# Optimization experiments

Measured on AMD Instinct MI355X. Metric: run time of the kernel, lower is better.

The kernel has to match this reference:

```python
"""Hybrid decoder layer with two parallel causal token mixers on one RMS-normalised input.
Branch A: dilated sliding-window attention (LongNet-style mixture of dilations (128,1),(512,4),(2048,16)) with a shared T5 relative-position bias.
Branch B: chunkwise-parallel mLSTM matrix memory (xLSTM).
Both branches come from one combined input projection, each has a SiLU gate path, each is projected to D_MODEL,
merged by per-channel sigmoid gates, then one output projection, residual add, final RMSNorm.
Input x: (BATCH, SEQ, D_MODEL) float32. Output: (BATCH, SEQ, D_MODEL).
"""
import math
import jax
import jax.numpy as jnp
from jax import lax

D_MODEL = 1024
BATCH = 8
SEQ = 4096
DEPTH = 1

A_HEADS = 16
A_HEAD_DIM = 64
A_WIDTH = A_HEADS * A_HEAD_DIM
DILATED_PATTERNS = ((128, 1), (512, 4), (2048, 16))
N_BUCKETS = 32
MAX_EXACT = N_BUCKETS // 2
MAX_DISTANCE = 2048
M_HEADS = 4
M_WIDTH = 2 * D_MODEL
M_HEAD_DIM = M_WIDTH // M_HEADS
CONV_K = 4
QKV_BLOCK = 4
CHUNK = 64
EPS = 1e-6
N_IN = 4 * A_WIDTH + 3 * M_WIDTH + 2 * D_MODEL
SPLIT_POINTS = (A_WIDTH, 2 * A_WIDTH, 3 * A_WIDTH, 4 * A_WIDTH, 4 * A_WIDTH + M_WIDTH, 4 * A_WIDTH + 2 * M_WIDTH, 4 * A_WIDTH + 3 * M_WIDTH)


def rmsnorm(x, g):
    xf = x.astype(jnp.float32)
    y = xf * lax.rsqrt(jnp.mean(xf * xf, axis=-1, keepdims=True) + EPS)
    return (y * g.astype(jnp.float32)).astype(x.dtype)


def t5_bucket(dist):
    large = MAX_EXACT + (jnp.log(jnp.maximum(dist, MAX_EXACT).astype(jnp.float32) / MAX_EXACT)
                         / math.log(MAX_DISTANCE / MAX_EXACT) * (N_BUCKETS - MAX_EXACT)).astype(jnp.int32)
    return jnp.where(dist < MAX_EXACT, dist, jnp.minimum(large, N_BUCKETS - 1))


def dilated_band_attention(q, k, v, rel_bias, window, dilation):
    '''Query t attends to t, t-d, t-2d, ..., t-window. Keys are gathered by stride d
    (residue-major reshape), giving a band of window//d steps on each stride-d subsequence.
    Returns per-position output (B,S,H,dh), row max (B,S,H) and softmax denominator (B,S,H).'''
    B, S, H, dh = q.shape
    band = window // dilation
    span = band * dilation
    s_pad = -(-S // span) * span
    L = s_pad // dilation
    nb = L // band

    def to_blocks(t):
        t = jnp.pad(t, ((0, 0), (0, s_pad - S), (0, 0), (0, 0)))
        t = t.reshape(B, L, dilation, H, dh).transpose(0, 2, 3, 1, 4)
        return t.reshape(B, dilation, H, nb, band, dh)

    def with_prev(t):
        prev = jnp.pad(t, ((0, 0), (0, 0), (0, 0), (1, 0), (0, 0), (0, 0)))[:, :, :, :-1]
        return jnp.concatenate([prev, t], axis=4)

    qb = to_blocks(q)
    kc = with_prev(to_blocks(k))
    vc = with_prev(to_blocks(v))
    logits = jnp.einsum('brhnqc,brhnkc->brhnqk', qb, kc, preferred_element_type=jnp.float32) * (dh ** -0.5)
    qi = jnp.arange(band)[:, None]
    kj = jnp.arange(2 * band)[None, :]
    delta = qi + band - kj
    bias = rel_bias.astype(jnp.float32)[t5_bucket(jnp.clip(delta, 0, band) * dilation)]
    bias = jnp.transpose(bias, (2, 0, 1))[:, None]
    key_pos = jnp.arange(nb)[:, None, None] * band + kj[None] - band
    valid = (delta >= 0) & (delta <= band) & (key_pos >= 0)
    logits = jnp.where(valid, logits + bias, -jnp.inf)
    m = jnp.max(logits, axis=-1)
    p = jnp.exp(logits - m[..., None])
    s = jnp.sum(p, axis=-1)
    o = jnp.einsum('brhnqk,brhnkc->brhnqc', p, vc.astype(jnp.float32)) / s[..., None]

    def from_blocks(t):
        t = t.reshape((B, dilation, H, L) + t.shape[5:])
        t = jnp.moveaxis(t, 3, 1)
        return t.reshape((B, s_pad, H) + t.shape[4:])[:, :S]

    return from_blocks(o), from_blocks(m), from_blocks(s)


def dilated_attention(q, k, v, rel_bias):
    B, S, H, dh = q.shape
    outs = [dilated_band_attention(q, k, v, rel_bias, w, d) for (w, d) in DILATED_PATTERNS]
    o = jnp.stack([t[0] for t in outs])
    m = jnp.stack([t[1] for t in outs])
    s = jnp.stack([t[2] for t in outs])
    wgt = jnp.exp(m - jnp.max(m, axis=0, keepdims=True)) * s
    out = jnp.sum(wgt[..., None] * o, axis=0) / jnp.sum(wgt, axis=0)[..., None]
    return out.reshape(B, S, H * dh)


def causal_depthwise_conv(x, w, b):
    S = x.shape[1]
    xp = jnp.pad(x, ((0, 0), (CONV_K - 1, 0), (0, 0)))
    y = b
    for tap in range(CONV_K):
        y = y + xp[:, tap:tap + S] * w[tap]
    return y


def block_diag_proj(x, w):
    B, S, C = x.shape
    return jnp.einsum('bsgi,gio->bsgo', x.reshape(B, S, C // QKV_BLOCK, QKV_BLOCK), w).reshape(B, S, C)


def mlstm_chunkwise(q, k, v, li, lf):
    '''Stabilised mLSTM: C_t = f_t C_{t-1} + i_t v_t k_t^T, n_t = f_t n_{t-1} + i_t k_t,
    h_t = (C_t q_t) / max(|n_t . q_t|, 1), i_t = exp(li_t), f_t = exp(lf_t), running-max stabiliser m.
    q, k, v: (B,S,H,dh); li, lf: (B,S,H). Returns (B,S,H,dh) float32.'''
    B, S, H, dh = q.shape
    nc = S // CHUNK

    def chunks(t):
        t = t.astype(jnp.float32).reshape((B, nc, CHUNK, H) + t.shape[3:])
        return jnp.moveaxis(jnp.moveaxis(t, 1, 0), 3, 2)

    qc, kc, vc = chunks(q), chunks(k) * (dh ** -0.5), chunks(v)
    lic, lfc = chunks(li), chunks(lf)
    tril = jnp.tril(jnp.ones((CHUNK, CHUNK), dtype=bool))

    def step(carry, xs):
        C, n, m = carry
        qt, kt, vt, it, ft = xs
        b = jnp.cumsum(ft, axis=-1)
        g = b[..., -1]
        D = jnp.where(tril, b[..., :, None] - b[..., None, :] + it[..., None, :], -jnp.inf)
        inter = b + m[..., None]
        m_t = jnp.maximum(inter, jnp.max(D, axis=-1))
        qk = jnp.einsum('bhtd,bhsd->bhts', qt, kt) * jnp.exp(D - m_t[..., None])
        w_inter = jnp.exp(inter - m_t)
        num = w_inter[..., None] * jnp.einsum('bhtd,bhde->bhte', qt, C) + jnp.einsum('bhts,bhse->bhte', qk, vt)
        den = w_inter * jnp.einsum('bhtd,bhd->bht', qt, n) + jnp.sum(qk, axis=-1)
        h = num / jnp.maximum(jnp.abs(den), jnp.exp(-m_t))[..., None]
        to_end = g[..., None] - b + it
        m_new = jnp.maximum(g + m, jnp.max(to_end, axis=-1))
        w_s = jnp.exp(to_end - m_new[..., None])
        decay = jnp.exp(g + m - m_new)
        C_new = decay[..., None, None] * C + jnp.einsum('bhsd,bhse->bhde', kt * w_s[..., None], vt)
        n_new = decay[..., None] * n + jnp.einsum('bhs,bhsd->bhd', w_s, kt)
        return (C_new, n_new, m_new), h

    init = (jnp.zeros((B, H, dh, dh), jnp.float32), jnp.zeros((B, H, dh), jnp.float32), jnp.zeros((B, H), jnp.float32))
    _, h = lax.scan(step, init, (qc, kc, vc, lic, lfc))
    return jnp.transpose(h, (1, 0, 3, 2, 4)).reshape(B, S, H, dh)


def mlstm_branch(x_m, z_m, o_m, conv_w, conv_b, wq, wk, wv, w_if, b_if, head_norm_g, skip):
    B, S, _ = x_m.shape
    x_c = jax.nn.silu(causal_depthwise_conv(x_m, conv_w, conv_b))
    q = block_diag_proj(x_c, wq)
    k = block_diag_proj(x_c, wk)
    v = block_diag_proj(x_m, wv)
    gate_pre = (jnp.concatenate([q, k, v], axis=-1) @ w_if + b_if).astype(jnp.float32)
    li = gate_pre[..., :M_HEADS]
    lf = jax.nn.log_sigmoid(gate_pre[..., M_HEADS:])
    heads = lambda t: t.reshape(B, S, M_HEADS, M_HEAD_DIM)
    h = mlstm_chunkwise(heads(q), heads(k), heads(v), li, lf)
    h = jax.nn.sigmoid(heads(o_m).astype(jnp.float32)) * h
    mu = jnp.mean(h, axis=-1, keepdims=True)
    var = jnp.mean(jnp.square(h - mu), axis=-1, keepdims=True)
    h = (h - mu) * lax.rsqrt(var + EPS) * head_norm_g.astype(jnp.float32).reshape(M_HEADS, M_HEAD_DIM)
    h = h.reshape(B, S, M_WIDTH) + skip * x_c
    return h * jax.nn.silu(z_m)


def setup_inputs(seed: int = 0) -> dict:
    key = jax.random.key(seed)
    ks = jax.random.split(key, 20)
    nrm = lambda k, shape, scale: jax.random.normal(k, shape, jnp.float32) * scale
    n_blocks = M_WIDTH // QKV_BLOCK
    x = nrm(ks[0], (BATCH, SEQ, D_MODEL), 1.0)
    norm_in_g = 1.0 + nrm(ks[1], (DEPTH, D_MODEL), 0.02)
    w_in = nrm(ks[2], (DEPTH, D_MODEL, N_IN), D_MODEL ** -0.5)
    gate_b = nrm(ks[3], (DEPTH, 2 * D_MODEL), 0.01)
    conv_w = nrm(ks[4], (DEPTH, CONV_K, M_WIDTH), CONV_K ** -0.5)
    conv_b = nrm(ks[5], (DEPTH, M_WIDTH), 0.01)
    wq_m = nrm(ks[6], (DEPTH, n_blocks, QKV_BLOCK, QKV_BLOCK), QKV_BLOCK ** -0.5)
    wk_m = nrm(ks[7], (DEPTH, n_blocks, QKV_BLOCK, QKV_BLOCK), QKV_BLOCK ** -0.5)
    wv_m = nrm(ks[8], (DEPTH, n_blocks, QKV_BLOCK, QKV_BLOCK), QKV_BLOCK ** -0.5)
    w_if = nrm(ks[9], (DEPTH, 3 * M_WIDTH, 2 * M_HEADS), (3 * M_WIDTH) ** -0.5)
    b_if = jnp.concatenate([nrm(ks[10], (DEPTH, M_HEADS), 0.1),
                            jnp.linspace(3.0, 6.0, M_HEADS)[None] + nrm(ks[11], (DEPTH, M_HEADS), 0.01)], axis=-1)
    head_norm_g = 1.0 + nrm(ks[12], (DEPTH, M_WIDTH), 0.02)
    skip_m = 1.0 + nrm(ks[13], (DEPTH, M_WIDTH), 0.02)
    w_pa = nrm(ks[14], (DEPTH, A_WIDTH, D_MODEL), A_WIDTH ** -0.5)
    w_pb = nrm(ks[15], (DEPTH, M_WIDTH, D_MODEL), M_WIDTH ** -0.5)
    w_out = nrm(ks[16], (DEPTH, D_MODEL, D_MODEL), D_MODEL ** -0.5)
    rel_bias = nrm(ks[17], (N_BUCKETS, A_HEADS), 0.3)
    norm_out_g = 1.0 + nrm(ks[18], (D_MODEL,), 0.02)
    return {'x': x, 'norm_in_g': norm_in_g, 'w_in': w_in, 'gate_b': gate_b, 'conv_w': conv_w, 'conv_b': conv_b,
            'wq_m': wq_m, 'wk_m': wk_m, 'wv_m': wv_m, 'w_if': w_if, 'b_if': b_if, 'head_norm_g': head_norm_g,
            'skip_m': skip_m, 'w_pa': w_pa, 'w_pb': w_pb, 'w_out': w_out, 'rel_bias': rel_bias, 'norm_out_g': norm_out_g}


def reference(x, norm_in_g, w_in, gate_b, conv_w, conv_b, wq_m, wk_m, wv_m, w_if, b_if, head_norm_g,
              skip_m, w_pa, w_pb, w_out, rel_bias, norm_out_g):
    B, S, _ = x.shape
    h = x
    for layer in range(DEPTH):
        xn = rmsnorm(h, norm_in_g[layer])
        proj = xn @ w_in[layer]
        q_a, k_a, v_a, z_a, x_m, z_m, o_m, gates = jnp.split(proj, SPLIT_POINTS, axis=-1)
        to_heads = lambda t: t.reshape(B, S, A_HEADS, A_HEAD_DIM)
        y_a = dilated_attention(to_heads(q_a), to_heads(k_a), to_heads(v_a), rel_bias)
        y_a = (y_a * jax.nn.silu(z_a)) @ w_pa[layer]
        y_m = mlstm_branch(x_m, z_m, o_m, conv_w[layer], conv_b[layer], wq_m[layer], wk_m[layer], wv_m[layer],
                           w_if[layer], b_if[layer], head_norm_g[layer], skip_m[layer]) @ w_pb[layer]
        g = jax.nn.sigmoid(gates.astype(jnp.float32) + gate_b[layer])
        g_a, g_m = jnp.split(g, 2, axis=-1)
        merged = g_a * y_a + g_m * y_m
        h = h + (merged @ w_out[layer]).astype(h.dtype)
    return rmsnorm(h, norm_out_g)
```

## Files before the change

### kernel.hip

```cpp
#define MK_ONE_LAUNCH 1
#include <hip/hip_runtime.h>
#include <hip/hip_cooperative_groups.h>
#include <cstdio>
#include <cstdint>
namespace cg = cooperative_groups;
#define LAS __attribute__((address_space(3)))
#define GAS __attribute__((address_space(1)))
typedef unsigned short bf16;
typedef unsigned v4u __attribute__((ext_vector_type(4)));
typedef unsigned v2u __attribute__((ext_vector_type(2)));
typedef float f32x4 __attribute__((ext_vector_type(4)));
typedef float f32x16 __attribute__((ext_vector_type(16)));
typedef short bf16x8 __attribute__((ext_vector_type(8)));
typedef short s16x4 __attribute__((ext_vector_type(4)));
typedef float f32x2_t __attribute__((ext_vector_type(2)));
typedef __bf16 bf16x2_t __attribute__((ext_vector_type(2)));

constexpr int NWAVES = 8, NTHR = 512;
constexpr int BATCH = 8, SEQ = 4096, DM = 1024, MTOK = BATCH * SEQ;
constexpr int AH = 16, AHD = 64, AW = 1024;
constexpr int MH = 4, MHD = 512, MW = 2048;
constexpr int NIN = 12288;
constexpr int C_QA = 0, C_KA = 1024, C_VA = 2048, C_ZA = 3072, C_XM = 4096, C_ZM = 6144, C_OM = 8192, C_G = 10240;
constexpr int CHUNK = 64, NCHUNK = SEQ / CHUNK;
constexpr float EPS = 1e-6f;
constexpr float LOG2E = 1.4426950408889634f;
constexpr float QSCALE = 0.125f * 1.4426950408889634f;

constexpr size_t MiB = 1u << 20;
constexpr size_t WS_CTL = 0;
constexpr size_t WS_WIN = 1 * MiB;
constexpr size_t WS_WPA = 25 * MiB;
constexpr size_t WS_WPB = 27 * MiB;
constexpr size_t WS_WOUT = 31 * MiB;
constexpr size_t WS_TAB = 33 * MiB;
constexpr size_t WS_GP = 34 * MiB;
constexpr size_t WS_SCAL = 38 * MiB;
constexpr size_t WS_HALO = 40 * MiB;
constexpr size_t WS_ST = 34 * MiB;
constexpr size_t WS_XN = 46 * MiB;
constexpr size_t WS_R0 = 110 * MiB;
constexpr size_t WS_R1 = 238 * MiB;
constexpr size_t WS_R2 = 366 * MiB;
constexpr size_t WS_S = 494 * MiB;
constexpr size_t WS_END = 512 * MiB;
constexpr size_t WS_QA = 238 * MiB, WS_KA = 302 * MiB, WS_VA = 366 * MiB;
constexpr size_t WS_O1 = 430 * MiB;
constexpr size_t WS_A1 = 238 * MiB;
constexpr size_t WS_G = 302 * MiB;
constexpr size_t WS_MRG = 430 * MiB;
constexpr int TAB_WC = 0;
constexpr int TAB_WM = 2048 * 8;
constexpr int TAB_G = 2 * 2048 * 8;
constexpr int TAB_BIAS = TAB_G + 512 * 16;
constexpr int TAB_END = TAB_BIAS + 3 * 16 * 132;

__device__ const unsigned char BUCKET[3][132] = {
 {0,1,2,3,4,5,6,7,8,9,10,11,12,13,14,15,16,16,16,16,16,16,17,17,17,17,17,17,17,17,18,18,18,18,18,18,18,18,18,18,19,19,19,19,19,19,19,19,19,19,19,19,19,19,20,20,20,20,20,20,20,20,20,20,20,20,20,20,20,20,20,20,20,21,21,21,21,21,21,21,21,21,21,21,21,21,21,21,21,21,21,21,21,21,21,21,21,21,21,22,22,22,22,22,22,22,22,22,22,22,22,22,22,22,22,22,22,22,22,22,22,22,22,22,22,22,22,22,22,0,0,0},
 {0,4,8,12,16,16,17,17,18,18,19,19,19,19,20,20,20,20,20,21,21,21,21,21,21,22,22,22,22,22,22,22,22,22,23,23,23,23,23,23,23,23,23,23,23,23,24,24,24,24,24,24,24,24,24,24,24,24,24,24,24,24,25,25,25,25,25,25,25,25,25,25,25,25,25,25,25,25,25,25,25,25,25,26,26,26,26,26,26,26,26,26,26,26,26,26,26,26,26,26,26,26,26,26,26,26,26,26,26,26,26,26,26,27,27,27,27,27,27,27,27,27,27,27,27,27,27,27,27,0,0,0},
 {0,16,18,19,20,21,21,22,22,23,23,23,24,24,24,24,25,25,25,25,25,26,26,26,26,26,26,26,26,27,27,27,27,27,27,27,27,27,27,28,28,28,28,28,28,28,28,28,28,28,28,28,29,29,29,29,29,29,29,29,29,29,29,29,29,29,29,29,29,29,30,30,30,30,30,30,30,30,30,30,30,30,30,30,30,30,30,30,30,30,30,30,30,30,30,31,31,31,31,31,31,31,31,31,31,31,31,31,31,31,31,31,31,31,31,31,31,31,31,31,31,31,31,31,31,31,31,31,31,0,0,0}};

#define DI __device__ __forceinline__
DI unsigned pk2(float lo, float hi) { f32x2_t v = {lo, hi}; bf16x2_t b = __builtin_convertvector(v, bf16x2_t); return __builtin_bit_cast(unsigned, b); }
DI float bflo(unsigned u) { return __uint_as_float(u << 16); }
DI float bfhi(unsigned u) { return __uint_as_float(u & 0xffff0000u); }
DI float sigmoidf_(float x) { return 1.0f / (1.0f + __expf(-x)); }
DI float siluf_(float x) { return x / (1.0f + __expf(-x)); }
DI float wave_sum(float v) {
#pragma unroll
    for (int o = 1; o < 64; o <<= 1) v += __shfl_xor(v, o);
    return v;
}
DI int wg_tid(int wv) { return wv * 64 + (int)__builtin_amdgcn_mbcnt_hi(~0u, __builtin_amdgcn_mbcnt_lo(~0u, 0u)); }
DI int wg_tid_local(int wv) { int z; asm volatile("v_mov_b32 %0, 0" : "=v"(z)); return wv * 64 + (int)__builtin_amdgcn_mbcnt_hi(~0u, __builtin_amdgcn_mbcnt_lo(~0u, (unsigned)z)); }
DI float bperm(float v, int srclane) { return __int_as_float(__builtin_amdgcn_ds_bpermute(srclane << 2, __float_as_int(v))); }
DI int crow(int r, int hi) { return (r & 3) + 8 * (r >> 2) + 4 * hi; }
#define MFMA32(a, b, c) __builtin_amdgcn_mfma_f32_32x32x16_bf16((a), (b), (c), 0, 0, 0)
DI s16x4 tr_read(const LAS unsigned char* p) { return __builtin_bit_cast(s16x4, __builtin_amdgcn_ds_read_tr16_b64_v4i16((LAS s16x4*)p)); }
DI bf16x8 cat8(s16x4 lo, s16x4 hi) { return __builtin_shufflevector(lo, hi, 0, 1, 2, 3, 4, 5, 6, 7); }
DI bf16x8 pack8(float a0, float a1, float a2, float a3, float a4, float a5, float a6, float a7) {
    v4u p; p.x = pk2(a0, a1); p.y = pk2(a2, a3); p.z = pk2(a4, a5); p.w = pk2(a6, a7); return __builtin_bit_cast(bf16x8, p);
}
namespace pg8 {
#define PG8_LAS __attribute__((address_space(3)))
typedef unsigned short bf16_t;
typedef short bf16x8 __attribute__((ext_vector_type(8)));
typedef float f32x4 __attribute__((ext_vector_type(4)));
typedef unsigned u32x4 __attribute__((ext_vector_type(4)));
constexpr int BM = 256, BK = 64, HALF = 128, HTB = HALF * BK * 2  , STAGE_BYTES = 8 * HTB, NXCD = 8, WGM = 8;

__host__ __device__ __forceinline__ int lds_byte(int r, int c) { const int st = (r >> 4) * 2 + (c >> 5), rr = r & 15, cc = c & 31, ob = rr * 64 + cc * 2; return st * 1024 + (ob ^ (((ob >> 9) & 1) << 5)); }
__host__ __device__ __forceinline__ void stage_rc(int b, int& R, int& C) { const int st = b / 1024, sb = b % 1024, swz = sb ^ (((sb >> 9) & 1) << 5); R = (st >> 1) * 16 + swz / 64; C = (st & 1) * 32 + (swz % 64) / 2; }
__host__ __device__ __forceinline__ int perm32(int rho) { const int n = rho >> 4, i = rho & 15; return 8 * (i >> 2) + 4 * n + (i & 3); }

struct Unit { int pm, pn; };
struct Gemm { const bf16_t* A; const bf16_t* Bt; int M, N, K; };

struct StaticOrder {
    int nM, nN, nwg, G, c;
    __host__ __device__ void init(int M, int N, int G_, int c_) { nM = M / BM; nN = N / BM; nwg = nM * nN; G = G_; c = c_; }
    __host__ __device__ bool next(int i, Unit& u) const {
        const long L = (long)i * G + c; if (L >= nwg) return false;
        int wgid = (int)L; { const int q = nwg / NXCD, r = nwg % NXCD, xcd = wgid % NXCD, off = wgid / NXCD; wgid = (xcd < r ? xcd * (q + 1) : r * (q + 1) + (xcd - r) * q) + off; }
        const int nig = WGM * nN, gid = wgid / nig, fm = gid * WGM, gsz = (nM - fm) < WGM ? (nM - fm) : WGM;
        u.pm = fm + ((wgid % nig) % gsz); u.pn = (wgid % nig) / gsz; return true;
    }
    __device__ __forceinline__ void a_ready(const Unit&) const {}
    __device__ __forceinline__ void done(const Unit&) const {}
};

}
namespace pg8 {
#define EPI_OPERATOR \
    static constexpr bool PERM = true, AFTER_DRAIN = false; \
    __device__ __forceinline__ void operator()(const f32x4 (&acc)[2][2][4][2], const Unit& u, int wr, int wc, int fr, int fq) const { \
        const int row0 = u.pm * BM + wr * 64 + fr, col0 = u.pn * BM + wc * 32 + 8 * fq; \
        _Pragma("unroll") for (int ai = 0; ai < 2; ++ai) \
        _Pragma("unroll") for (int m = 0; m < 4; ++m) \
        _Pragma("unroll") for (int bj = 0; bj < 2; ++bj) store8(row0 + ai * HALF + m * 16, col0 + bj * HALF, acc[ai][bj][m][0], acc[ai][bj][m][1]); \
    }
DI ::v4u pack_bf16x8(f32x4 v0, f32x4 v1) { ::v4u w; w.x = ::pk2(v0[0], v0[1]); w.y = ::pk2(v0[2], v0[3]); w.z = ::pk2(v1[0], v1[1]); w.w = ::pk2(v1[2], v1[3]); return w; }
DI void unpack_bf16x8(::v4u w, f32x4& v0, f32x4& v1) { v0 = (f32x4){::bflo(w.x), ::bfhi(w.x), ::bflo(w.y), ::bfhi(w.y)}; v1 = (f32x4){::bflo(w.z), ::bfhi(w.z), ::bflo(w.w), ::bfhi(w.w)}; }

struct EpiXM {
    bf16_t* xm; bf16_t* halo;
    DI void store8(int row, int col, f32x4 v0, f32x4 v1) const {
        const ::v4u w = pack_bf16x8(v0, v1);
// ... 389 lines not shown
            const int crow0 = 128 * kh + 16 * ks + 8 * hi + q4;
            const LAS unsigned char* pa = lds + XC_OFF + crow0 * TP + (32 * si + 16 * gidx + 4 * p4) * 2;
            const LAS unsigned char* pb = lds + QT_OFF + crow0 * TP + (32 * ti + 16 * gidx + 4 * p4) * 2;
            const bf16x8 af = cat8(tr_read(pa), tr_read(pa + 4 * TP));
            const bf16x8 bfr = cat8(tr_read(pb), tr_read(pb + 4 * TP));
            sacc = MFMA32(af, bfr, sacc);
        }
#pragma unroll
        for (int ks = 0; ks < 4; ++ks) {
            const int crow1 = 64 * kq + 16 * ks + 8 * hi + q4;
            const LAS unsigned char* pc_ = lds + XC_OFF + crow1 * TP + (32 * ti + 16 * gidx + 4 * p4) * 2;
            const LAS unsigned char* pm_ = lds + XM_OFF + crow1 * TP + (32 * ti + 16 * gidx + 4 * p4) * 2;
            const bf16x8 ac = cat8(tr_read(pc_), tr_read(pc_ + 4 * TP));
            const bf16x8 am = cat8(tr_read(pm_), tr_read(pm_ + 4 * TP));
            const int c0 = 512 * h + 256 * hh + 64 * kq + 16 * ks + 8 * hi;
            const bf16x8 bc = *(const bf16x8*)(T.WcT + (l31 & 7) * 2048 + c0);
            const bf16x8 bm = *(const bf16x8*)(T.WmT + (l31 & 7) * 2048 + c0);
            gacc = MFMA32(ac, bc, gacc);
            gacc = MFMA32(am, bm, gacc);
        }
    }
    if (l31 < 8) {
#pragma unroll
        for (int r = 0; r < 16; ++r) ((LAS float*)(lds + GRED_OFF))[(kq * 64 + 32 * ti + crow(r, hi)) * 8 + l31] = gacc[r];
    }
    __syncthreads();
    if (kh == 1) {
#pragma unroll
        for (int g4 = 0; g4 < 4; ++g4) *(LAS f32x4*)(lds + RED_OFF + ((w & 3) * 4 + g4) * 1024 + lane * 16) = (f32x4){sacc[4 * g4], sacc[4 * g4 + 1], sacc[4 * g4 + 2], sacc[4 * g4 + 3]};
    }
    __syncthreads();
    { const LAS float* gr = (const LAS float*)(lds + GRED_OFF);
      T.gp[((size_t)h * MTOK + tok0) * 8 + tid] = gr[tid] + gr[512 + tid] + gr[1024 + tid] + gr[1536 + tid]; }
    if (kh == 0) {
        float tot[16];
#pragma unroll
        for (int g4 = 0; g4 < 4; ++g4) {
            const f32x4 o = *(const LAS f32x4*)(lds + RED_OFF + ((w & 3) * 4 + g4) * 1024 + lane * 16);
            tot[4 * g4] = sacc[4 * g4] + o[0]; tot[4 * g4 + 1] = sacc[4 * g4 + 1] + o[1]; tot[4 * g4 + 2] = sacc[4 * g4 + 2] + o[2]; tot[4 * g4 + 3] = sacc[4 * g4 + 3] + o[3];
        }
        char* sp = (char*)T.S + (size_t)((b * 4 + h) * 64 + c) * 8192;
#pragma unroll
        for (int kk = 0; kk < 2; ++kk)
            *(bf16x8*)(sp + ((2 * si + kk) * 2 + ti) * 1024 + lane * 16) = pack8(tot[8 * kk], tot[8 * kk + 1], tot[8 * kk + 2], tot[8 * kk + 3], tot[8 * kk + 4], tot[8 * kk + 5], tot[8 * kk + 6], tot[8 * kk + 7]);
    }
    __syncthreads();
}
DI void phase(LAS unsigned char* lds, const Tensors& T, int G, int blk, int wv) {
    for (int u = blk; u < BATCH * NCHUNK * MH; u += G) unit(lds, T, u, wv);
}
}
namespace mscan {
constexpr int P_OFF = 0;
constexpr int DEN_OFF = 131072;
constexpr int NS_OFF = DEN_OFF + 2048;
constexpr int TMP_OFF = NS_OFF + 4096, SCW_OFF = TMP_OFF + 128, LDS_BYTES = SCW_OFF + 8 * 512;
static_assert(LDS_BYTES <= 163840, "scan LDS");
struct Tensors { const bf16* q; const bf16* k; const bf16* v; const bf16* S; const float* gp; const float* bif; float* scal; bf16* hm; };

DI float logsigmoid_(float x) { return fminf(x, 0.f) - log1pf(__expf(-fabsf(x))); }
DI void unpack8(bf16x8 f, float (&o)[8]) {
    const v4u u = __builtin_bit_cast(v4u, f);
    o[0] = bflo(u.x); o[1] = bfhi(u.x); o[2] = bflo(u.y); o[3] = bfhi(u.y); o[4] = bflo(u.z); o[5] = bfhi(u.z); o[6] = bflo(u.w); o[7] = bfhi(u.w);
}

DI void unit(LAS unsigned char* lds, const Tensors& T, int bh, int es, int tid_in) {
    const int tid_ = wg_tid_local(tid_in);
    const int tid = tid_, lane = tid & 63, l31 = lane & 31, hi = lane >> 5, wid = __builtin_amdgcn_readfirstlane(tid >> 6);
    const int eg = wid & 1, dq = wid >> 1;
    const int b = bh >> 2, h = bh & 3;
    LAS float* sTmp = (LAS float*)(lds + TMP_OFF);
    float* scal = T.scal + (size_t)bh * 3 * SEQ;
    {
        float li[8], cs[8];
        const float bi = T.bif[h], bf_ = T.bif[4 + h];
        float run = 0.f;
        const float* gpb = T.gp + (size_t)b * SEQ * 8 + h;
        const unsigned toff = (unsigned)tid * 64u;
#pragma unroll
        for (int k = 0; k < 8; ++k) { li[k] = bi; cs[k] = bf_; }
#pragma unroll
        for (int hh = 0; hh < 4; ++hh) {
            const float* p = gpb + (size_t)hh * MTOK * 8;
#pragma unroll
            for (int k = 0; k < 8; ++k) { li[k] += p[toff + k * 8]; cs[k] += p[toff + k * 8 + 4]; }
        }
#pragma unroll
        for (int k = 0; k < 8; ++k) { run += logsigmoid_(cs[k]); cs[k] = run; }
        float inc = run;
#pragma unroll
        for (int o = 1; o < 64; o <<= 1) { const float t = bperm(inc, lane >= o ? lane - o : lane); if (lane >= o) inc += t; }
        if (lane == 63) sTmp[wid] = inc;
        __syncthreads();
        float base = inc - run;
        for (int w2 = 0; w2 < wid; ++w2) base += sTmp[w2];
        __syncthreads();
        float av[8], mloc = -3.0e38f, cm[8];
#pragma unroll
        for (int k = 0; k < 8; ++k) { cs[k] += base; av[k] = li[k] - cs[k]; mloc = fmaxf(mloc, av[k]); cm[k] = mloc; }
        float minc = mloc;
#pragma unroll
        for (int o = 1; o < 64; o <<= 1) { const float t = bperm(minc, lane >= o ? lane - o : lane); if (lane >= o) minc = fmaxf(minc, t); }
        if (lane == 63) sTmp[wid] = minc;
        __syncthreads();
        float mbase = bperm(minc, lane > 0 ? lane - 1 : 0); if (lane == 0) mbase = -3.0e38f;
        for (int w2 = 0; w2 < wid; ++w2) mbase = fmaxf(mbase, sTmp[w2]);
#pragma unroll
        for (int k = 0; k < 8; ++k) {
            const float Mt = fmaxf(mbase, cm[k]);
            scal[0 * SEQ + 8 * tid + k] = av[k]; scal[1 * SEQ + 8 * tid + k] = Mt; scal[2 * SEQ + 8 * tid + k] = __expf(-(cs[k] + Mt));
        }
        ((LAS float*)(lds + NS_OFF))[tid] = 0.f; ((LAS float*)(lds + NS_OFF))[512 + tid] = 0.f;
        __threadfence();
        __syncthreads();
    }
    f32x16 cst[4];
#pragma unroll
    for (int i = 0; i < 4; ++i) cst[i] = (f32x16){};
    const char* qb = (const char*)T.q + (size_t)bh * NCHUNK * 65536 + (size_t)dq * 16384;
    const char* kb = (const char*)T.k + (size_t)bh * NCHUNK * 65536 + (size_t)dq * 16384;
    const char* vb = (const char*)T.v + (size_t)bh * NCHUNK * 65536 + (size_t)(es * 2 + eg) * 4096;
    const char* sb = (const char*)T.S + (size_t)bh * NCHUNK * 8192 + (size_t)dq * 2048;
    const unsigned loff = (unsigned)lane * 16u;
    const float* sa = scal; const float* sm = scal + SEQ; const float* sthr = scal + 2 * SEQ;
    bf16* hg = T.hm + (size_t)b * SEQ * 2048 + 512 * h + 64 * es;
    int zv = 0; asm volatile("" : "+v"(zv));
    float Mc = sm[zv];
    LAS float* sca = (LAS float*)(lds + SCW_OFF) + wid * 128;
    bf16x8 fb[16]; bf16x8 sf[2]; bf16x8 vfr[4];
    float a_l, m_l, thr_l;
#pragma unroll
    for (int f = 0; f < 16; ++f) fb[f] = *(const bf16x8*)(qb + f * 1024 + loff);
    sf[0] = *(const bf16x8*)(sb + loff); sf[1] = *(const bf16x8*)(sb + 1024 + loff);
#pragma unroll
    for (int ks = 0; ks < 4; ++ks) vfr[ks] = *(const bf16x8*)(vb + ks * 1024 + loff);
    a_l = sa[lane]; m_l = sm[lane]; thr_l = sthr[lane];
#pragma unroll 1
    for (int c = 0; c < NCHUNK; ++c) {
        const int cur = c & 1;
        LAS float* nsc = (LAS float*)(lds + NS_OFF) + cur * 512; LAS float* nsn = (LAS float*)(lds + NS_OFF) + (cur ^ 1) * 512;
        LAS float* denp = (LAS float*)(lds + DEN_OFF) + cur * 256;
        LAS unsigned char* pbuf = lds + P_OFF + cur * 65536;
        const char* kc = kb + (size_t)c * 65536;
        const int cn = (c + 1 < NCHUNK) ? c + 1 : c;
        const char* qn_ = qb + (size_t)cn * 65536; const char* sn_ = sb + (size_t)cn * 8192; const char* vn_ = vb + (size_t)cn * 65536;
        const float Mc2 = bperm(m_l, 63 + zv);
        const float Mt0 = bperm(m_l, l31), Mt1 = bperm(m_l, 32 + l31);
        const float thr0 = bperm(thr_l, l31), thr1 = bperm(thr_l, 32 + l31);
        sca[lane] = a_l; sca[64 + lane] = __expf(a_l - Mc2);
        a_l = sa[64 * cn + lane]; m_l = sm[64 * cn + lane]; thr_l = sthr[64 * cn + lane];
        bf16x8 pf[2]; float psum_own = 0.f;
        {
            const f32x4 aown0 = *(const LAS f32x4*)(sca + 16 * dq + 4 * hi), aown1 = *(const LAS f32x4*)(sca + 16 * dq + 8 + 4 * hi);
            const float aw[8] = {aown0[0], aown0[1], aown0[2], aown0[3], aown1[0], aown1[1], aown1[2], aown1[3]};
#pragma unroll
            for (int tt = 0; tt < 2; ++tt) {
                const int t = 32 * tt + l31; const float Mt = tt ? Mt1 : Mt0;
                float sv[8]; unpack8(sf[tt], sv);
                float pw[8]; float ps = 0.f;
#pragma unroll
                for (int j = 0; j < 8; ++j) { const int s = 16 * dq + 8 * (j >> 2) + 4 * hi + (j & 3); pw[j] = (s <= t) ? sv[j] * __expf(aw[j] - Mt) : 0.f; ps += pw[j]; }
                pf[tt] = pack8(pw[0], pw[1], pw[2], pw[3], pw[4], pw[5], pw[6], pw[7]);
                if (tt == eg) psum_own = ps;
            }
            sf[0] = *(const bf16x8*)(sn_ + loff); sf[1] = *(const bf16x8*)(sn_ + 1024 + loff);
        }
        f32x16 ao[2]; ao[0] = (f32x16){}; ao[1] = (f32x16){};
        float qn = 0.f;
#pragma unroll
        for (int i = 0; i < 4; ++i)
#pragma unroll
            for (int s = 0; s < 2; ++s) {
                const int g0 = (i * 2 + s) * 2;
                const bf16x8 cb = pack8(cst[i][8 * s + 0], cst[i][8 * s + 1], cst[i][8 * s + 2], cst[i][8 * s + 3], cst[i][8 * s + 4], cst[i][8 * s + 5], cst[i][8 * s + 6], cst[i][8 * s + 7]);
                ao[0] = MFMA32(cb, fb[g0], ao[0]);
                ao[1] = MFMA32(cb, fb[g0 + 1], ao[1]);
                {
                    float qv[8]; unpack8(eg ? fb[g0 + 1] : fb[g0], qv);
                    const f32x4 n0 = *(const LAS f32x4*)(nsc + 128 * dq + 32 * i + 16 * s + 4 * hi), n1 = *(const LAS f32x4*)(nsc + 128 * dq + 32 * i + 16 * s + 8 + 4 * hi);
                    qn += qv[0] * n0[0] + qv[1] * n0[1] + qv[2] * n0[2] + qv[3] * n0[3] + qv[4] * n1[0] + qv[5] * n1[1] + qv[6] * n1[2] + qv[7] * n1[3];
                }
                fb[g0] = *(const bf16x8*)(kc + (((g0) & 3) * 4 + ((g0) >> 2)) * 1024 + loff);
                fb[g0 + 1] = *(const bf16x8*)(kc + (((g0 + 1) & 3) * 4 + ((g0 + 1) >> 2)) * 1024 + loff);
                __builtin_amdgcn_sched_barrier(0);
            }
        {
            const float Mt = eg ? Mt1 : Mt0;
            float d = __expf(Mc - Mt) * qn + psum_own;
            d += bperm(d, lane ^ 32);
            if (hi == 0) denp[dq * 64 + 32 * eg + l31] = d;
            const float rs0 = __expf(Mc - Mt0), rs1 = __expf(Mc - Mt1);
#pragma unroll
            for (int r = 0; r < 16; ++r) { ao[0][r] *= rs0; ao[1][r] *= rs1; }
        }
        ao[0] = MFMA32(dq == 0 ? vfr[0] : dq == 1 ? vfr[1] : dq == 2 ? vfr[2] : vfr[3], pf[0], ao[0]);
        ao[1] = MFMA32(dq == 0 ? vfr[0] : dq == 1 ? vfr[1] : dq == 2 ? vfr[2] : vfr[3], pf[1], ao[1]);
#pragma unroll
        for (int g = 0; g < 4; ++g)
#pragma unroll
            for (int tt = 0; tt < 2; ++tt)
                *(LAS f32x4*)(pbuf + ((((dq * 2 + eg) * 4 + g) * 2 + tt) * 1024) + lane * 16) = (f32x4){ao[tt][4 * g], ao[tt][4 * g + 1], ao[tt][4 * g + 2], ao[tt][4 * g + 3]};
        const float decay = __expf(Mc - Mc2);
#pragma unroll
        for (int i = 0; i < 4; ++i)
#pragma unroll
            for (int r = 0; r < 16; ++r) cst[i][r] *= decay;
        float nacc[2] = {0.f, 0.f};
#pragma unroll
        for (int ks = 0; ks < 4; ++ks) {
            const f32x4 c0 = *(const LAS f32x4*)(sca + 64 + 16 * ks + 4 * hi), c1 = *(const LAS f32x4*)(sca + 64 + 16 * ks + 8 + 4 * hi);
            const float cw[8] = {c0[0], c0[1], c0[2], c0[3], c1[0], c1[1], c1[2], c1[3]};
            float vv[8]; unpack8(vfr[ks], vv);
            const bf16x8 vw = pack8(vv[0] * cw[0], vv[1] * cw[1], vv[2] * cw[2], vv[3] * cw[3], vv[4] * cw[4], vv[5] * cw[5], vv[6] * cw[6], vv[7] * cw[7]);
            vfr[ks] = *(const bf16x8*)(vn_ + ks * 1024 + loff);
#pragma unroll
            for (int i = 0; i < 4; ++i) {
                const int g = ks * 4 + i;
                cst[i] = MFMA32(fb[g], vw, cst[i]);
                if ((i >> 1) == eg) {
                    float kv[8]; unpack8(fb[g], kv);
                    nacc[i & 1] += kv[0] * cw[0] + kv[1] * cw[1] + kv[2] * cw[2] + kv[3] * cw[3] + kv[4] * cw[4] + kv[5] * cw[5] + kv[6] * cw[6] + kv[7] * cw[7];
                }
                fb[g] = *(const bf16x8*)(qn_ + g * 1024 + loff);
                __builtin_amdgcn_sched_barrier(0);
            }
        }
#pragma unroll
        for (int ii = 0; ii < 2; ++ii) {
            float v = nacc[ii]; v += bperm(v, lane ^ 32);
            const int dk = 128 * dq + 32 * (2 * eg + ii) + l31;
            if (hi == 0) nsn[dk] = decay * nsc[dk] + v;
        }
        __syncthreads();
#pragma unroll
        for (int tt = 0; tt < 2; ++tt) {
            f32x4 nm = {0.f, 0.f, 0.f, 0.f};
#pragma unroll
            for (int src = 0; src < 4; ++src) nm += *(const LAS f32x4*)(pbuf + ((((src * 2 + eg) * 4 + dq) * 2 + tt) * 1024) + lane * 16);
            const int t = 32 * tt + l31;
            const float den = denp[t] + denp[64 + t] + denp[128 + t] + denp[192 + t];
            const float dn = fmaxf(fabsf(den), tt ? thr1 : thr0);
            const float inv = 1.0f / dn;
            v2u wv; wv.x = pk2(nm[0] * inv, nm[1] * inv); wv.y = pk2(nm[2] * inv, nm[3] * inv);
            *(v2u*)(hg + (size_t)(64 * c + t) * 2048 + 32 * eg + 8 * dq + 4 * hi) = wv;
        }
        Mc = Mc2;
    }
    __syncthreads();
}
DI void phase(LAS unsigned char* lds, const Tensors& T, int G, int blk, int wv) {
#pragma unroll 1
    for (int u = blk; u < 256; u += G) {
        const int xcd = u & 7, j = u >> 3;
        unit(lds, T, xcd * 4 + (j >> 3), j & 7, wv);
    }
}
}
namespace mpost {
constexpr int GSTR = 576;
constexpr int XC_OFF = 0, WV_OFF = 128 * GSTR, LDS_BYTES = WV_OFF + 128 * 64;
struct Tensors { bf16* hm; const bf16* om; const bf16* kimg; const float* wv; const float* hng; const float* skip; };

DI void unit(LAS unsigned char* lds, const Tensors& T, int u, int tid_in) {
    const int tid_ = wg_tid_local(tid_in);
    const int tid = tid_;
    const int h = u & 3, c = (u >> 2) & 63, b = u >> 8;
#pragma unroll
    for (int k = 0; k < 2; ++k) {
        const int id = tid + 512 * k, pb = id & 7, g = id >> 3, ks = pb >> 1, hi_ = pb & 1;
        const char* src = (const char*)T.kimg + ((size_t)((b * 4 + h) * 64 + c) * 64 + (g >> 3) * 4 + ks) * 1024 + (4 * (g & 7) + 32 * hi_) * 16;
        const v4u r0 = *(const v4u*)(src), r1 = *(const v4u*)(src + 16), r2 = *(const v4u*)(src + 32), r3 = *(const v4u*)(src + 48);
        const unsigned a0[4] = {r0.x, r0.y, r0.z, r0.w}, a1[4] = {r1.x, r1.y, r1.z, r1.w}, a2[4] = {r2.x, r2.y, r2.z, r2.w}, a3[4] = {r3.x, r3.y, r3.z, r3.w};
#pragma unroll
        for (int m = 0; m < 4; ++m) {
            const int tok = 16 * ks + 8 * (m >> 1) + 4 * hi_ + 2 * (m & 1);
            v2u e0, e1;
            e0.x = (a0[m] & 0xffffu) | (a1[m] << 16); e0.y = (a2[m] & 0xffffu) | (a3[m] << 16);
            e1.x = (a0[m] >> 16) | (a1[m] & 0xffff0000u); e1.y = (a2[m] >> 16) | (a3[m] & 0xffff0000u);
            *(LAS v2u*)(lds + XC_OFF + g * GSTR + tok * 8) = e0;
            *(LAS v2u*)(lds + XC_OFF + g * GSTR + (tok + 1) * 8) = e1;
        }
    }
    *(LAS f32x4*)(lds + WV_OFF + tid * 16) = *(const f32x4*)(T.wv + (size_t)(128 * h) * 16 + tid * 4);
    __syncthreads();
    const int t5 = tid >> 4, seg = tid & 15;
#pragma unroll 1
    for (int pass = 0; pass < 2; ++pass) {
        const int t = t5 + 32 * pass;
        const size_t rowu = ((size_t)b * SEQ + 64 * c + 32 * pass) * 2048 + 512 * h;
        char* hmb = (char*)(T.hm + rowu); const char* omb = (const char*)(T.om + rowu);
        const char* gnb = (const char*)(T.hng + 512 * h); const char* skb = (const char*)(T.skip + 512 * h);
        const unsigned voff = (unsigned)(t5 * 4096 + seg * 8), soff = (unsigned)(seg * 16);
        float uv[32];
        float sum = 0.f;
#pragma unroll
        for (int k = 0; k < 8; ++k) {
            const int gi = seg + 16 * k;
// ... 326 lines not shown
```

Baseline: 2.432 ms.

## Repartition mLSTM scan work across waves with LDS-shared V and bf16 partials

Reorganises the chunkwise mLSTM recurrent scan so each of the 8 waves owns a 64-row slice of the key dimension for both value halves, instead of a (dq, eg) split. Each wave then holds its own normaliser slice and keeps separate q and k fragment sets. V tiles are now staged once per chunk into double-buffered LDS and shared across waves, replacing the per-wave register copies. Output partials are written to LDS as bf16 instead of fp32, and the q·n and k·c dot products use packed bf16 dot2 instructions. The intent is to cut redundant global loads and LDS traffic. The cost is an 8-way cross-wave reduction instead of 4-way, plus some precision loss from rounding the partials and normaliser to bf16.

```diff
diff --git a/kernel.hip b/kernel.hip
--- a/kernel.hip
+++ b/kernel.hip
@@ -73,6 +73,7 @@
 }
 DI int wg_tid(int wv) { return wv * 64 + (int)__builtin_amdgcn_mbcnt_hi(~0u, __builtin_amdgcn_mbcnt_lo(~0u, 0u)); }
 DI int wg_tid_local(int wv) { int z; asm volatile("v_mov_b32 %0, 0" : "=v"(z)); return wv * 64 + (int)__builtin_amdgcn_mbcnt_hi(~0u, __builtin_amdgcn_mbcnt_lo(~0u, (unsigned)z)); }
+DI float dot2bf(unsigned a, unsigned b, float acc) { return __builtin_amdgcn_fdot2_f32_bf16(__builtin_bit_cast(bf16x2_t, a), __builtin_bit_cast(bf16x2_t, b), acc, false); }
 DI float bperm(float v, int srclane) { return __int_as_float(__builtin_amdgcn_ds_bpermute(srclane << 2, __float_as_int(v))); }
 DI int crow(int r, int hi) { return (r & 3) + 8 * (r >> 2) + 4 * hi; }
 #define MFMA32(a, b, c) __builtin_amdgcn_mfma_f32_32x32x16_bf16((a), (b), (c), 0, 0, 0)
@@ -568,10 +569,12 @@
 }
 namespace mscan {
 constexpr int P_OFF = 0;
-constexpr int DEN_OFF = 131072;
-constexpr int NS_OFF = DEN_OFF + 2048;
-constexpr int TMP_OFF = NS_OFF + 4096, SCW_OFF = TMP_OFF + 128, LDS_BYTES = SCW_OFF + 8 * 512;
-static_assert(LDS_BYTES <= 163840, "scan LDS");
+constexpr int V_OFF = 131072;
+constexpr int DEN_OFF = V_OFF + 16384;
+constexpr int NS_OFF = DEN_OFF + 4096;
+constexpr int NSB_OFF = NS_OFF + 2048;
+constexpr int TMP_OFF = NSB_OFF + 1024, SCW_OFF = TMP_OFF + 128, LDS_BYTES = SCW_OFF + 8 * 640;
+static_assert(LDS_BYTES <= 163840 - 16, "scan LDS");
 struct Tensors { const bf16* q; const bf16* k; const bf16* v; const bf16* S; const float* gp; const float* bif; float* scal; bf16* hm; };
 
 DI float logsigmoid_(float x) { return fminf(x, 0.f) - log1pf(__expf(-fabsf(x))); }
@@ -583,7 +586,6 @@
 DI void unit(LAS unsigned char* lds, const Tensors& T, int bh, int es, int tid_in) {
     const int tid_ = wg_tid_local(tid_in);
     const int tid = tid_, lane = tid & 63, l31 = lane & 31, hi = lane >> 5, wid = __builtin_amdgcn_readfirstlane(tid >> 6);
-    const int eg = wid & 1, dq = wid >> 1;
     const int b = bh >> 2, h = bh & 3;
     LAS float* sTmp = (LAS float*)(lds + TMP_OFF);
     float* scal = T.scal + (size_t)bh * 3 * SEQ;
@@ -626,48 +628,54 @@
             const float Mt = fmaxf(mbase, cm[k]);
             scal[0 * SEQ + 8 * tid + k] = av[k]; scal[1 * SEQ + 8 * tid + k] = Mt; scal[2 * SEQ + 8 * tid + k] = __expf(-(cs[k] + Mt));
         }
-        ((LAS float*)(lds + NS_OFF))[tid] = 0.f; ((LAS float*)(lds + NS_OFF))[512 + tid] = 0.f;
+        ((LAS float*)(lds + NS_OFF))[tid] = 0.f; ((LAS unsigned short*)(lds + NSB_OFF))[tid] = 0;
         __threadfence();
         __syncthreads();
     }
-    f32x16 cst[4];
-#pragma unroll
-    for (int i = 0; i < 4; ++i) cst[i] = (f32x16){};
-    const char* qb = (const char*)T.q + (size_t)bh * NCHUNK * 65536 + (size_t)dq * 16384;
-    const char* kb = (const char*)T.k + (size_t)bh * NCHUNK * 65536 + (size_t)dq * 16384;
-    const char* vb = (const char*)T.v + (size_t)bh * NCHUNK * 65536 + (size_t)(es * 2 + eg) * 4096;
-    const char* sb = (const char*)T.S + (size_t)bh * NCHUNK * 8192 + (size_t)dq * 2048;
+    f32x16 cst[2][2];
+#pragma unroll
+    for (int id = 0; id < 2; ++id)
+#pragma unroll
+        for (int ie = 0; ie < 2; ++ie) cst[id][ie] = (f32x16){};
+    const char* qb = (const char*)T.q + (size_t)bh * NCHUNK * 65536 + (size_t)wid * 8192;
+    const char* kb = (const char*)T.k + (size_t)bh * NCHUNK * 65536 + (size_t)wid * 8192;
+    const char* vb = (const char*)T.v + (size_t)bh * NCHUNK * 65536 + (size_t)es * 8192 + (size_t)wid * 1024;
+    const char* sb = (const char*)T.S + (size_t)bh * NCHUNK * 8192 + (size_t)(wid & 3) * 2048;
     const unsigned loff = (unsigned)lane * 16u;
     const float* sa = scal; const float* sm = scal + SEQ; const float* sthr = scal + 2 * SEQ;
     bf16* hg = T.hm + (size_t)b * SEQ * 2048 + 512 * h + 64 * es;
     int zv = 0; asm volatile("" : "+v"(zv));
     float Mc = sm[zv];
-    LAS float* sca = (LAS float*)(lds + SCW_OFF) + wid * 128;
-    bf16x8 fb[16]; bf16x8 sf[2]; bf16x8 vfr[4];
+    LAS float* sca = (LAS float*)(lds + SCW_OFF) + wid * 160;
+    LAS float* nsw = (LAS float*)(lds + NS_OFF) + 64 * wid; LAS unsigned short* nsb = (LAS unsigned short*)(lds + NSB_OFF) + 64 * wid;
+    bf16x8 fb[16]; bf16x8 sf[2]; bf16x8 vnext;
     float a_l, m_l, thr_l;
 #pragma unroll
-    for (int f = 0; f < 16; ++f) fb[f] = *(const bf16x8*)(qb + f * 1024 + loff);
+    for (int g = 0; g < 8; ++g) fb[g] = *(const bf16x8*)(qb + g * 1024 + loff);
+#pragma unroll
+    for (int g = 0; g < 8; ++g) fb[8 + g] = *(const bf16x8*)(kb + ((g & 1) * 4 + (g >> 1)) * 1024 + loff);
     sf[0] = *(const bf16x8*)(sb + loff); sf[1] = *(const bf16x8*)(sb + 1024 + loff);
-#pragma unroll
-    for (int ks = 0; ks < 4; ++ks) vfr[ks] = *(const bf16x8*)(vb + ks * 1024 + loff);
+    *(LAS bf16x8*)(lds + V_OFF + wid * 1024 + lane * 16) = *(const bf16x8*)(vb + loff);
     a_l = sa[lane]; m_l = sm[lane]; thr_l = sthr[lane];
+    __syncthreads();
 #pragma unroll 1
     for (int c = 0; c < NCHUNK; ++c) {
         const int cur = c & 1;
-        LAS float* nsc = (LAS float*)(lds + NS_OFF) + cur * 512; LAS float* nsn = (LAS float*)(lds + NS_OFF) + (cur ^ 1) * 512;
-        LAS float* denp = (LAS float*)(lds + DEN_OFF) + cur * 256;
+        LAS float* denp = (LAS float*)(lds + DEN_OFF) + cur * 512;
         LAS unsigned char* pbuf = lds + P_OFF + cur * 65536;
-        const char* kc = kb + (size_t)c * 65536;
+        const LAS unsigned char* vcur = lds + V_OFF + cur * 8192; LAS unsigned char* vnxt = lds + V_OFF + (cur ^ 1) * 8192;
         const int cn = (c + 1 < NCHUNK) ? c + 1 : c;
-        const char* qn_ = qb + (size_t)cn * 65536; const char* sn_ = sb + (size_t)cn * 8192; const char* vn_ = vb + (size_t)cn * 65536;
+        const char* qn_ = qb + (size_t)cn * 65536; const char* kn_ = kb + (size_t)cn * 65536; const char* sn_ = sb + (size_t)cn * 8192;
+        vnext = *(const bf16x8*)(vb + (size_t)cn * 65536 + loff);
         const float Mc2 = bperm(m_l, 63 + zv);
         const float Mt0 = bperm(m_l, l31), Mt1 = bperm(m_l, 32 + l31);
         const float thr0 = bperm(thr_l, l31), thr1 = bperm(thr_l, 32 + l31);
-        sca[lane] = a_l; sca[64 + lane] = __expf(a_l - Mc2);
+        { const float cwl = __expf(a_l - Mc2); sca[lane] = a_l; sca[64 + lane] = cwl; ((LAS unsigned short*)(sca + 128))[lane] = (unsigned short)(pk2(cwl, 0.f) & 0xffffu); }
         a_l = sa[64 * cn + lane]; m_l = sm[64 * cn + lane]; thr_l = sthr[64 * cn + lane];
-        bf16x8 pf[2]; float psum_own = 0.f;
+        const int ksw = wid & 3, iew = wid >> 2;
+        bf16x8 pf[2]; float psum[2];
         {
-            const f32x4 aown0 = *(const LAS f32x4*)(sca + 16 * dq + 4 * hi), aown1 = *(const LAS f32x4*)(sca + 16 * dq + 8 + 4 * hi);
+            const f32x4 aown0 = *(const LAS f32x4*)(sca + 16 * ksw + 4 * hi), aown1 = *(const LAS f32x4*)(sca + 16 * ksw + 8 + 4 * hi);
             const float aw[8] = {aown0[0], aown0[1], aown0[2], aown0[3], aown1[0], aown1[1], aown1[2], aown1[3]};
 #pragma unroll
             for (int tt = 0; tt < 2; ++tt) {
@@ -675,90 +683,116 @@
                 float sv[8]; unpack8(sf[tt], sv);
                 float pw[8]; float ps = 0.f;
 #pragma unroll
-                for (int j = 0; j < 8; ++j) { const int s = 16 * dq + 8 * (j >> 2) + 4 * hi + (j & 3); pw[j] = (s <= t) ? sv[j] * __expf(aw[j] - Mt) : 0.f; ps += pw[j]; }
+                for (int j = 0; j < 8; ++j) { const int s = 16 * ksw + 8 * (j >> 2) + 4 * hi + (j & 3); pw[j] = (s <= t) ? sv[j] * __expf(aw[j] - Mt) : 0.f; ps += pw[j]; }
                 pf[tt] = pack8(pw[0], pw[1], pw[2], pw[3], pw[4], pw[5], pw[6], pw[7]);
-                if (tt == eg) psum_own = ps;
+                psum[tt] = ps;
             }
             sf[0] = *(const bf16x8*)(sn_ + loff); sf[1] = *(const bf16x8*)(sn_ + 1024 + loff);
         }
-        f32x16 ao[2]; ao[0] = (f32x16){}; ao[1] = (f32x16){};
-        float qn = 0.f;
-#pragma unroll
-        for (int i = 0; i < 4; ++i)
-#pragma unroll
-            for (int s = 0; s < 2; ++s) {
-                const int g0 = (i * 2 + s) * 2;
-                const bf16x8 cb = pack8(cst[i][8 * s + 0], cst[i][8 * s + 1], cst[i][8 * s + 2], cst[i][8 * s + 3], cst[i][8 * s + 4], cst[i][8 * s + 5], cst[i][8 * s + 6], cst[i][8 * s + 7]);
-                ao[0] = MFMA32(cb, fb[g0], ao[0]);
-                ao[1] = MFMA32(cb, fb[g0 + 1], ao[1]);
-                {
-                    float qv[8]; unpack8(eg ? fb[g0 + 1] : fb[g0], qv);
-                    const f32x4 n0 = *(const LAS f32x4*)(nsc + 128 * dq + 32 * i + 16 * s + 4 * hi), n1 = *(const LAS f32x4*)(nsc + 128 * dq + 32 * i + 16 * s + 8 + 4 * hi);
-                    qn += qv[0] * n0[0] + qv[1] * n0[1] + qv[2] * n0[2] + qv[3] * n0[3] + qv[4] * n1[0] + qv[5] * n1[1] + qv[6] * n1[2] + qv[7] * n1[3];
+        const float rs0 = __expf(Mc - Mt0), rs1 = __expf(Mc - Mt1);
+#pragma unroll
+        for (int ie = 0; ie < 2; ++ie) {
+            f32x16 ao[2]; ao[0] = (f32x16){}; ao[1] = (f32x16){};
+            float qn[2] = {0.f, 0.f};
+#pragma unroll
+            for (int id = 0; id < 2; ++id)
+#pragma unroll
+                for (int s = 0; s < 2; ++s) {
+                    const int g0 = (id * 2 + s) * 2;
+                    const bf16x8 cb = pack8(cst[id][ie][8 * s + 0], cst[id][ie][8 * s + 1], cst[id][ie][8 * s + 2], cst[id][ie][8 * s + 3], cst[id][ie][8 * s + 4], cst[id][ie][8 * s + 5], cst[id][ie][8 * s + 6], cst[id][ie][8 * s + 7]);
+                    ao[0] = MFMA32(cb, fb[g0], ao[0]);
+                    ao[1] = MFMA32(cb, fb[g0 + 1], ao[1]);
+                    if (ie == 0) {
+                        const v2u n0 = *(const LAS v2u*)(nsb + 32 * id + 16 * s + 4 * hi), n1 = *(const LAS v2u*)(nsb + 32 * id + 16 * s + 8 + 4 * hi);
+#pragma unroll
+                        for (int tt = 0; tt < 2; ++tt) {
+                            const v4u qv = __builtin_bit_cast(v4u, fb[g0 + tt]);
+                            float q_ = qn[tt];
+                            q_ = dot2bf(qv.x, n0.x, q_); q_ = dot2bf(qv.y, n0.y, q_); q_ = dot2bf(qv.z, n1.x, q_); q_ = dot2bf(qv.w, n1.y, q_);
+                            qn[tt] = q_;
+                        }
+                    } else {
+                        fb[g0] = *(const bf16x8*)(qn_ + g0 * 1024 + loff);
+                        fb[g0 + 1] = *(const bf16x8*)(qn_ + (g0 + 1) * 1024 + loff);
+                    }
+                    __builtin_amdgcn_sched_barrier(0);
                 }
-                fb[g0] = *(const bf16x8*)(kc + (((g0) & 3) * 4 + ((g0) >> 2)) * 1024 + loff);
-                fb[g0 + 1] = *(const bf16x8*)(kc + (((g0 + 1) & 3) * 4 + ((g0 + 1) >> 2)) * 1024 + loff);
-                __builtin_amdgcn_sched_barrier(0);
-            }
-        {
-            const float Mt = eg ? Mt1 : Mt0;
-            float d = __expf(Mc - Mt) * qn + psum_own;
-            d += bperm(d, lane ^ 32);
-            if (hi == 0) denp[dq * 64 + 32 * eg + l31] = d;
-            const float rs0 = __expf(Mc - Mt0), rs1 = __expf(Mc - Mt1);
+            if (ie == 0) {
+                float d0 = rs0 * qn[0] + (wid < 4 ? psum[0] : 0.f), d1 = rs1 * qn[1] + (wid < 4 ? psum[1] : 0.f);
+                d0 += bperm(d0, lane ^ 32); d1 += bperm(d1, lane ^ 32);
+                if (hi == 0) { denp[wid * 64 + l31] = d0; denp[wid * 64 + 32 + l31] = d1; }
+            }
 #pragma unroll
             for (int r = 0; r < 16; ++r) { ao[0][r] *= rs0; ao[1][r] *= rs1; }
-        }
-        ao[0] = MFMA32(dq == 0 ? vfr[0] : dq == 1 ? vfr[1] : dq == 2 ? vfr[2] : vfr[3], pf[0], ao[0]);
-        ao[1] = MFMA32(dq == 0 ? vfr[0] : dq == 1 ? vfr[1] : dq == 2 ? vfr[2] : vfr[3], pf[1], ao[1]);
-#pragma unroll
-        for (int g = 0; g < 4; ++g)
+            if (ie == iew) {
+                const bf16x8 vown = *(const LAS bf16x8*)(vcur + (iew * 4 + ksw) * 1024 + lane * 16);
+                ao[0] = MFMA32(vown, pf[0], ao[0]); ao[1] = MFMA32(vown, pf[1], ao[1]);
+            }
 #pragma unroll
             for (int tt = 0; tt < 2; ++tt)
-                *(LAS f32x4*)(pbuf + ((((dq * 2 + eg) * 4 + g) * 2 + tt) * 1024) + lane * 16) = (f32x4){ao[tt][4 * g], ao[tt][4 * g + 1], ao[tt][4 * g + 2], ao[tt][4 * g + 3]};
+#pragma unroll
+                for (int g4 = 0; g4 < 4; ++g4) {
+                    v2u pw_; pw_.x = pk2(ao[tt][4 * g4], ao[tt][4 * g4 + 1]); pw_.y = pk2(ao[tt][4 * g4 + 2], ao[tt][4 * g4 + 3]);
+                    *(LAS v2u*)(pbuf + ((((wid * 2 + ie) * 2 + tt) * 4 + g4) * 512) + lane * 8) = pw_;
+                }
+        }
         const float decay = __expf(Mc - Mc2);
 #pragma unroll
-        for (int i = 0; i < 4; ++i)
-#pragma unroll
-            for (int r = 0; r < 16; ++r) cst[i][r] *= decay;
+        for (int id = 0; id < 2; ++id)
+#pragma unroll
+            for (int ie = 0; ie < 2; ++ie)
+#pragma unroll
+                for (int r = 0; r < 16; ++r) cst[id][ie][r] *= decay;
         float nacc[2] = {0.f, 0.f};
 #pragma unroll
         for (int ks = 0; ks < 4; ++ks) {
             const f32x4 c0 = *(const LAS f32x4*)(sca + 64 + 16 * ks + 4 * hi), c1 = *(const LAS f32x4*)(sca + 64 + 16 * ks + 8 + 4 * hi);
             const float cw[8] = {c0[0], c0[1], c0[2], c0[3], c1[0], c1[1], c1[2], c1[3]};
-            float vv[8]; unpack8(vfr[ks], vv);
-            const bf16x8 vw = pack8(vv[0] * cw[0], vv[1] * cw[1], vv[2] * cw[2], vv[3] * cw[3], vv[4] * cw[4], vv[5] * cw[5], vv[6] * cw[6], vv[7] * cw[7]);
-            vfr[ks] = *(const bf16x8*)(vn_ + ks * 1024 + loff);
-#pragma unroll
-            for (int i = 0; i < 4; ++i) {
-                const int g = ks * 4 + i;
-                cst[i] = MFMA32(fb[g], vw, cst[i]);
-                if ((i >> 1) == eg) {
-                    float kv[8]; unpack8(fb[g], kv);
-                    nacc[i & 1] += kv[0] * cw[0] + kv[1] * cw[1] + kv[2] * cw[2] + kv[3] * cw[3] + kv[4] * cw[4] + kv[5] * cw[5] + kv[6] * cw[6] + kv[7] * cw[7];
+            const v2u cwb0 = *(const LAS v2u*)((const LAS unsigned short*)(sca + 128) + 16 * ks + 4 * hi), cwb1 = *(const LAS v2u*)((const LAS unsigned short*)(sca + 128) + 16 * ks + 8 + 4 * hi);
+            bf16x8 vw[2];
+#pragma unroll
+            for (int ie = 0; ie < 2; ++ie) {
+                float vv[8]; unpack8(*(const LAS bf16x8*)(vcur + (ie * 4 + ks) * 1024 + lane * 16), vv);
+                vw[ie] = pack8(vv[0] * cw[0], vv[1] * cw[1], vv[2] * cw[2], vv[3] * cw[3], vv[4] * cw[4], vv[5] * cw[5], vv[6] * cw[6], vv[7] * cw[7]);
+            }
+#pragma unroll
+            for (int id = 0; id < 2; ++id) {
+                const int g = 8 + ks * 2 + id;
+                cst[id][0] = MFMA32(fb[g], vw[0], cst[id][0]);
+                cst[id][1] = MFMA32(fb[g], vw[1], cst[id][1]);
+                {
+                    const v4u kv = __builtin_bit_cast(v4u, fb[g]);
+                    float na = nacc[id];
+                    na = dot2bf(kv.x, cwb0.x, na); na = dot2bf(kv.y, cwb0.y, na); na = dot2bf(kv.z, cwb1.x, na); na = dot2bf(kv.w, cwb1.y, na);
+                    nacc[id] = na;
                 }
-                fb[g] = *(const bf16x8*)(qn_ + g * 1024 + loff);
-                __builtin_amdgcn_sched_barrier(0);
-            }
-        }
-#pragma unroll
-        for (int ii = 0; ii < 2; ++ii) {
-            float v = nacc[ii]; v += bperm(v, lane ^ 32);
-            const int dk = 128 * dq + 32 * (2 * eg + ii) + l31;
-            if (hi == 0) nsn[dk] = decay * nsc[dk] + v;
-        }
+                fb[g] = *(const bf16x8*)(kn_ + (id * 4 + ks) * 1024 + loff);
+            }
+            __builtin_amdgcn_sched_barrier(0);
+        }
+#pragma unroll
+        for (int id = 0; id < 2; ++id) {
+            float v = nacc[id]; v += bperm(v, lane ^ 32);
+            if (hi == 0) { const float nv = decay * nsw[32 * id + l31] + v; nsw[32 * id + l31] = nv; nsb[32 * id + l31] = (unsigned short)(pk2(nv, 0.f) & 0xffffu); }
+        }
+        *(LAS bf16x8*)(vnxt + wid * 1024 + lane * 16) = vnext;
         __syncthreads();
 #pragma unroll
         for (int tt = 0; tt < 2; ++tt) {
-            f32x4 nm = {0.f, 0.f, 0.f, 0.f};
-#pragma unroll
-            for (int src = 0; src < 4; ++src) nm += *(const LAS f32x4*)(pbuf + ((((src * 2 + eg) * 4 + dq) * 2 + tt) * 1024) + lane * 16);
+            float nm[4] = {0.f, 0.f, 0.f, 0.f};
+#pragma unroll
+            for (int src = 0; src < 8; ++src) {
+                const v2u pv = *(const LAS v2u*)(pbuf + ((((src * 2 + iew) * 2 + tt) * 4 + ksw) * 512) + lane * 8);
+                nm[0] += bflo(pv.x); nm[1] += bfhi(pv.x); nm[2] += bflo(pv.y); nm[3] += bfhi(pv.y);
+            }
             const int t = 32 * tt + l31;
-            const float den = denp[t] + denp[64 + t] + denp[128 + t] + denp[192 + t];
+            float den = 0.f;
+#pragma unroll
+            for (int src = 0; src < 8; ++src) den += denp[src * 64 + t];
             const float dn = fmaxf(fabsf(den), tt ? thr1 : thr0);
             const float inv = 1.0f / dn;
             v2u wv; wv.x = pk2(nm[0] * inv, nm[1] * inv); wv.y = pk2(nm[2] * inv, nm[3] * inv);
-            *(v2u*)(hg + (size_t)(64 * c + t) * 2048 + 32 * eg + 8 * dq + 4 * hi) = wv;
+            *(v2u*)(hg + (size_t)(64 * c + t) * 2048 + 32 * iew + 8 * ksw + 4 * hi) = wv;
         }
         Mc = Mc2;
     }
```

After: 2.378 ms. 1.02x faster.
